# Optimization experiments

Hardware: AMD Instinct MI355X
Metric: run time of the kernel (lower is better)

The kernel has to match this reference:

```python
import jax, jax.numpy as jnp
from jax import lax
import numpy as np

D_MODEL = 1024
BATCH = 16
SEQ = 256
DEPTH = 2
DEC_BATCH = 4
DEC_SEQ = 2048
PAST_LEN = 512

GRID_W = 64
HEAD_DIM = 64
H_A = 8
KVH_A = 2
H_B = 4
H_C = 4
WINDOW = 128
BLOCK = 128
NA_ROWS = 8
NA_COLS = 16
ROPE_BASE = 10000.0
N_EXPERTS = 16
CAPACITY_FACTOR = 2
D_FF = 1024
LN_EPS = 1e-6


F32 = jnp.float32


def _split_sizes():
    qa, kva = H_A * HEAD_DIM, KVH_A * HEAD_DIM
    b, c = H_B * HEAD_DIM, H_C * HEAD_DIM
    return [qa, kva, kva, b, b, b, c, c, c, c]


def _layernorm(x, g, b):
    xf = x.astype(F32)
    mu = xf.mean(-1, keepdims=True)
    var = jnp.square(xf - mu).mean(-1, keepdims=True)
    return ((xf - mu) * lax.rsqrt(var + LN_EPS) * g.astype(F32) + b.astype(F32)).astype(x.dtype)


def _modulation(cond, w, b):
    m = jax.nn.silu(cond) @ w + b
    return [p[:, None, :] for p in jnp.split(m, 6, axis=-1)]


def _project(h, w_in):
    bsz, L = h.shape[:2]
    pts = np.cumsum(_split_sizes())[:-1].tolist()
    qa, ka, va, qb, kb, vb, qc, kc, vc, gc = jnp.split(h @ w_in, pts, axis=-1)
    hd = lambda t, n: t.reshape(bsz, L, n, HEAD_DIM)
    return (hd(qa, H_A), hd(ka, KVH_A), hd(va, KVH_A), hd(qb, H_B), hd(kb, H_B), hd(vb, H_B),
            hd(qc, H_C), hd(kc, H_C), hd(vc, H_C), gc)


def _axial_rope(x):
    L = x.shape[1]
    t = np.arange(L)
    row, col = t // GRID_W, t % GRID_W
    half = HEAD_DIM // 2
    inv = 1.0 / (ROPE_BASE ** (np.arange(0, half, 2) / half))

    def rot(xp, pos):
        ang = jnp.asarray(pos[:, None] * inv[None, :], F32)
        cos, sin = jnp.cos(ang)[None, :, None, :], jnp.sin(ang)[None, :, None, :]
        x1, x2 = jnp.split(xp.astype(F32), 2, axis=-1)
        return jnp.concatenate([x1 * cos - x2 * sin, x1 * sin + x2 * cos], -1)

    xr, xc = jnp.split(x, 2, axis=-1)
    return jnp.concatenate([rot(xr, row), rot(xc, col)], -1).astype(x.dtype)


def _to_blocks(x):
    bsz, L = x.shape[:2]
    return jnp.moveaxis(x.reshape(bsz, L // BLOCK, BLOCK, *x.shape[2:]), 1, 0)


def _from_blocks(x):
    x = jnp.moveaxis(x, 0, 1)
    return x.reshape(x.shape[0], -1, *x.shape[3:])


def _gqa_attn(q, k, v, mask=None, sink=None):
    bsz, Q, H, d = q.shape
    kvh = k.shape[2]
    g = H // kvh
    qg = q.reshape(bsz, Q, kvh, g, d)
    s = jnp.einsum('bqhgd,bkhd->bhgqk', qg, k).astype(F32) * (d ** -0.5)
    if mask is not None:
        s = jnp.where(mask, s, -jnp.inf)
    m = s.max(-1, keepdims=True)
    if sink is not None:
        sk = sink.astype(F32).reshape(kvh, g, 1, 1)
        m = jnp.maximum(m, sk)
    p = jnp.exp(s - m)
    den = p.sum(-1, keepdims=True)
    if sink is not None:
        den = den + jnp.exp(sk - m)
    o = jnp.einsum('bhgqk,bkhd->bqhgd', (p / den).astype(v.dtype), v)
    return o.reshape(bsz, Q, H, d)


def _ctx_attn(q, k, v, sink=None):
    out = lax.map(lambda qb: _gqa_attn(qb, k, v, None, sink), _to_blocks(q))
    return _from_blocks(out)


def _window_attn_latent(q, k, v, kc, vc, sink):
    bsz, L = q.shape[:2]
    nb = L // BLOCK
    Lc = kc.shape[1]

    def windows(t):
        tb = jnp.pad(t, [(0, 0), (BLOCK, BLOCK), (0, 0), (0, 0)]).reshape(bsz, nb + 2, BLOCK, *t.shape[2:])
        return jnp.moveaxis(jnp.concatenate([tb[:, :-2], tb[:, 1:-1], tb[:, 2:]], axis=2), 1, 0)

    qi = np.arange(nb)[:, None, None] * BLOCK + np.arange(BLOCK)[None, :, None]
    kj = np.arange(nb)[:, None, None] * BLOCK - BLOCK + np.arange(3 * BLOCK)[None, None, :]
    band = (np.abs(qi - kj) <= WINDOW) & (kj >= 0) & (kj < L)
    full = jnp.asarray(np.concatenate([band, np.ones((nb, BLOCK, Lc), bool)], -1))

    def blk(args):
        qb, kb, vb, mb = args
        return _gqa_attn(qb, jnp.concatenate([kb, kc], 1), jnp.concatenate([vb, vc], 1), mb, sink)

    out = lax.map(blk, (_to_blocks(q), windows(k), windows(v), full))
    return _from_blocks(out)


def _na_indices(L):
    rows = L // GRID_W
    kh, kw = min(NA_ROWS, rows), min(NA_COLS, GRID_W)
    t = np.arange(L)
    r, c = t // GRID_W, t % GRID_W
    rs = np.clip(r - kh // 2, 0, rows - kh)
    cs = np.clip(c - kw // 2, 0, GRID_W - kw)
    kr = rs[:, None, None] + np.arange(kh)[None, :, None]
    kc = cs[:, None, None] + np.arange(kw)[None, None, :]
    kr, kc = np.broadcast_arrays(kr, kc)
    idx = (kr * GRID_W + kc).reshape(L, kh * kw)
    dr = (kr - r[:, None, None]).reshape(L, -1) + NA_ROWS - 1
    dc = (kc - c[:, None, None]).reshape(L, -1) + NA_COLS - 1
    return idx, dr, dc


def _na_latent(q, k, v, kc, vc, rpb):
    bsz, L, H, d = q.shape
    nb = L // BLOCK
    idx, dr, dc = _na_indices(L)
    K = idx.shape[1]
    bias = jnp.moveaxis(rpb[:, dr, dc].reshape(H, nb, BLOCK, K), 1, 0)
    scale = d ** -0.5

    def blk(args):
        qb, ib, bb = args
        kn, vn = k[:, ib], v[:, ib]
        s_nb = jnp.einsum('bqhd,bqkhd->bhqk', qb, kn).astype(F32) * scale + bb.astype(F32)
        s_cx = jnp.einsum('bqhd,bkhd->bhqk', qb, kc).astype(F32) * scale
        p = jax.nn.softmax(jnp.concatenate([s_nb, s_cx], -1), axis=-1).astype(v.dtype)
        return (jnp.einsum('bhqk,bqkhd->bqhd', p[..., :K], vn)
                + jnp.einsum('bhqk,bkhd->bqhd', p[..., K:], vc))

    out = lax.map(blk, (_to_blocks(q), jnp.asarray(idx.reshape(nb, BLOCK, K), jnp.int32), bias))
    return _from_blocks(out)


def _retention_dir(q, k, v, log_gamma, s0):
    j = np.arange(BLOCK).astype(np.float32)
    rel = j[:, None] - j[None, :]
    lg = log_gamma.astype(F32)
    dmat = jnp.where(jnp.asarray(rel >= 0), jnp.exp(lg[:, None, None] * np.maximum(rel, 0.0)), 0.0)
    xi = jnp.exp(lg[None, :] * (j[:, None] + 1.0))
    zeta = jnp.exp(lg[None, :] * (BLOCK - 1.0 - j)[:, None])
    g_chunk = jnp.exp(lg * BLOCK)

    def step(S, args):
        qc, kc, vc = args
        inner = jnp.einsum('bhij,bjhe->bihe', jnp.einsum('bihd,bjhd->bhij', qc, kc) * dmat, vc)
        cross = jnp.einsum('bihd,bhde->bihe', qc, S) * xi[None, :, :, None]
        S = S * g_chunk[None, :, None, None] + jnp.einsum('bjhd,bjhe->bhde', kc * zeta[None, :, :, None], vc)
        return S, inner + cross

    S, out = lax.scan(step, s0.astype(F32), (_to_blocks(q), _to_blocks(k), _to_blocks(v)))
    return _from_blocks(out), S


def _retention(q, k, v, lg, s0_f, s0_b):
    qf, kf, vf = q.astype(F32), k.astype(F32) * (HEAD_DIM ** -0.5), v.astype(F32)
    of, sf = _retention_dir(qf, kf, vf, lg[0], s0_f)
    ob, sb = _retention_dir(qf[:, ::-1], kf[:, ::-1], vf[:, ::-1], lg[1], s0_b)
    return of + ob[:, ::-1], sf, sb


def _retention_out(o, g, gn_w):
    mu = o.mean(-1, keepdims=True)
    var = jnp.square(o - mu).mean(-1, keepdims=True)
    on = ((o - mu) * lax.rsqrt(var + LN_EPS)).reshape(*g.shape) * gn_w.astype(F32)
    return (jax.nn.silu(g.astype(F32)) * on).astype(g.dtype)


def _mixer_context(h, w_in, w_out, sink, lg, gn_w):
    bsz, L = h.shape[:2]
    qa, ka, va, qb, kb, vb, qc, kc, vc, gc = _project(h, w_in)
    oa = _ctx_attn(qa, ka, va, sink)
    ob = _ctx_attn(qb, kb, vb)
    z = jnp.zeros((bsz, H_C, HEAD_DIM, HEAD_DIM), F32)
    oc, sf, sb = _retention(qc, kc, vc, lg, z, z)
    cat = jnp.concatenate([oa.reshape(bsz, L, -1), ob.reshape(bsz, L, -1), _retention_out(oc, gc, gn_w)], -1)
    return cat @ w_out, (ka, va, kb, vb, jnp.stack([sf, sb], 1))


def _mixer_latent(h, cak, cav, cbk, cbv, cst, w_in, w_out, sink, rpb, lg, gn_w):
    bsz, L = h.shape[:2]
    qa, ka, va, qb, kb, vb, qc, kc, vc, gc = _project(h, w_in)
    oa = _window_attn_latent(_axial_rope(qa), _axial_rope(ka), va, cak, cav, sink)
    ob = _na_latent(qb, kb, vb, cbk, cbv, rpb)
    oc, _, _ = _retention(qc, kc, vc, lg, cst[:, 0], cst[:, 1])
    cat = jnp.concatenate([oa.reshape(bsz, L, -1), ob.reshape(bsz, L, -1), _retention_out(oc, gc, gn_w)], -1)
    return cat @ w_out


def _expert_choice(h, w_router, w_gate_up, w_down):
    n = h.shape[1]
    cap = CAPACITY_FACTOR * n // N_EXPERTS
    aff = jax.nn.softmax((h @ w_router).astype(F32), axis=-1)
    gate, idx = lax.top_k(jnp.swapaxes(aff, 1, 2), cap)

    def per_request(hb, ib, gb):
        xe = hb[ib]
        a, b = jnp.split(jnp.einsum('ecd,edf->ecf', xe, w_gate_up), 2, axis=-1)
        ye = jnp.einsum('ecf,efd->ecd', jax.nn.silu(a) * b, w_down) * gb[..., None].astype(hb.dtype)
        return jnp.zeros_like(hb).at[ib.reshape(-1)].add(ye.reshape(-1, hb.shape[-1]))

    return jax.vmap(per_request)(h, idx, gate)


def setup_inputs(seed: int = 0) -> dict:
    key = jax.random.key(seed)
    ks = jax.random.split(key, 26)
    beta = (8 * DEPTH) ** -0.25
    d_in = sum(_split_sizes())
    nrm = lambda k, shape, s=1.0: jax.random.normal(k, shape, F32) * s
    dec0 = jnp.asarray(np.log(-np.log(1.0 - 2.0 ** (-5.0 - np.arange(H_C)))), F32)
    return {
        "x_prompt": nrm(ks[0], (BATCH, SEQ, D_MODEL)),
        "x_sample": nrm(ks[1], (DEC_BATCH, DEC_SEQ, D_MODEL)),
        "cache_attn_a_k": nrm(ks[2], (DEC_BATCH, DEPTH, PAST_LEN, KVH_A, HEAD_DIM)),
        "cache_attn_a_v": nrm(ks[3], (DEC_BATCH, DEPTH, PAST_LEN, KVH_A, HEAD_DIM)),
        "cache_attn_b_k": nrm(ks[4], (DEC_BATCH, DEPTH, PAST_LEN, H_B, HEAD_DIM)),
        "cache_attn_b_v": nrm(ks[5], (DEC_BATCH, DEPTH, PAST_LEN, H_B, HEAD_DIM)),
        "state_ret": nrm(ks[6], (DEC_BATCH, DEPTH, 2, H_C, HEAD_DIM, HEAD_DIM)),
        "c": nrm(ks[7], (DEC_BATCH, D_MODEL)),
        "c_ctx": nrm(ks[8], (D_MODEL,)),
        "w_ada": nrm(ks[9], (DEPTH, D_MODEL, 6 * D_MODEL), 0.5 * D_MODEL ** -0.5),
        "b_ada": nrm(ks[10], (DEPTH, 6 * D_MODEL), 0.01),
        "w_in": nrm(ks[11], (DEPTH, D_MODEL, d_in), D_MODEL ** -0.5),
        "w_out": nrm(ks[12], (DEPTH, D_MODEL, D_MODEL), beta * D_MODEL ** -0.5),
        "attn_sink": nrm(ks[13], (DEPTH, H_A), 0.5),
        "na_rpb": nrm(ks[14], (DEPTH, H_B, 2 * NA_ROWS - 1, 2 * NA_COLS - 1), 0.5),
        "ret_decay": jnp.broadcast_to(dec0, (DEPTH, 2, H_C)) + nrm(ks[15], (DEPTH, 2, H_C), 0.05),
        "ret_gn": 1.0 + nrm(ks[16], (DEPTH, H_C * HEAD_DIM), 0.02),
        "ln1_g": 1.0 + nrm(ks[17], (DEPTH, D_MODEL), 0.02),
        "ln1_b": nrm(ks[18], (DEPTH, D_MODEL), 0.01),
        "ln2_g": 1.0 + nrm(ks[19], (DEPTH, D_MODEL), 0.02),
        "ln2_b": nrm(ks[20], (DEPTH, D_MODEL), 0.01),
# ... rest of the reference not shown
```

## Files before the change

kernel.hip:

```cpp
#include <hip/hip_runtime.h>
#include <hip/hip_cooperative_groups.h>
#include <cstdio>
namespace cg = cooperative_groups;

#define DI __device__ __forceinline__
typedef short bf16x8 __attribute__((ext_vector_type(8)));
typedef float f32x16 __attribute__((ext_vector_type(16)));
typedef __bf16 bf2_t __attribute__((ext_vector_type(2)));
typedef float f2_t __attribute__((ext_vector_type(2)));
typedef unsigned short u16;
typedef unsigned u32x4 __attribute__((ext_vector_type(4)));
typedef float f32x4 __attribute__((ext_vector_type(4)));
typedef float f32x2 __attribute__((ext_vector_type(2)));

#define MFMA(a, b, c) __builtin_amdgcn_mfma_f32_32x32x16_bf16((a), (b), (c), 0, 0, 0)

#define PROBE 0
constexpr int NTOK = 12288;
constexpr int NCTX = 4096;
constexpr int DM = 1024;
constexpr int DIN = 2560;
constexpr int LDT = 72;
constexpr int LDT2 = 136;
constexpr int NROWS_E = 1536;
constexpr float NEG = -1e30f;
constexpr float ALPHA = 1.41421356237f;

constexpr size_t OFF_AK = 12582912, OFF_AV = 13631488, OFF_BK = 14680064, OFF_BV = 16777216, OFF_ST = 18874368;

struct Params {
  const float *x_prompt, *x_sample, *cak, *cav, *cbk, *cbv, *state, *c, *c_ctx, *w_ada, *b_ada, *w_in, *w_out, *sink, *rpb,
      *decay, *gn, *ln1g, *ln1b, *ln2g, *ln2b, *w_router, *w_gu, *w_down;
  float* out;
  float *MOD, *ROPE, *X, *PRE, *KVS, *AFF, *SELGATE;
  int* SELTOK;
  u16 *QKV, *CAT, *H2, *ACT;
  u16* YE;
  int* INV;
  unsigned* BAR;
  long never;
};

DI unsigned pack2(float a, float b) {
  f2_t v = {a, b};
  bf2_t r = __builtin_convertvector(v, bf2_t);
  return __builtin_bit_cast(unsigned, r);
}
DI int otid() { int x = threadIdx.x; asm volatile("" : "+v"(x)); return x; }
DI float bflo(unsigned u) { return __uint_as_float(u << 16); }
DI float bfhi(unsigned u) { return __uint_as_float(u & 0xffff0000u); }
DI int crow(int i, int h) { return (i & 3) + 8 * (i >> 2) + 4 * h; }
DI float silu(float x) { return x / (1.f + __expf(-x)); }
DI float wave_sum(float v) {
#pragma unroll
  for (int o = 32; o >= 1; o >>= 1) v += __shfl_xor(v, o);
  return v;
}
DI bf16x8 mk8(unsigned a, unsigned b, unsigned c, unsigned d) {
  uint4 u = {a, b, c, d};
  return __builtin_bit_cast(bf16x8, u);
}


#define XB_TMO 128
#define XB_XCNT(j) (256 + 64 * (j))
#define XB_XSUB(j) (1280 + 64 * (j))
#define XB_XGEN(j) (2304 + 64 * (j))
#define XB_TOP 3328
#define XB_TOPGEN 3392
#define XCD_BAR_WORDS 3456
#define XB_SPIN_CAP (1u << 20)
DI unsigned xb_ld(unsigned* p) { return __hip_atomic_load(p, __ATOMIC_RELAXED, __HIP_MEMORY_SCOPE_AGENT); }
DI unsigned xb_add(unsigned* p, unsigned v) { return __hip_atomic_fetch_add(p, v, __ATOMIC_RELAXED, __HIP_MEMORY_SCOPE_AGENT); }
DI unsigned xb_xcc_id() { return (unsigned)__builtin_amdgcn_s_getreg((3 << 11) | 20) & 0xFu; }
#define XB_SPIN(cond, bar)                                                            \
  do {                                                                                \
    unsigned _sp = 0;                                                                 \
    while (cond) {                                                                    \
      __builtin_amdgcn_s_sleep(1);                                                    \
      if ((++_sp & 255u) == 0u) {                                                     \
        if (xb_ld(&(bar)[XB_TMO])) break;                                             \
        if (_sp > XB_SPIN_CAP) { atomicAdd(&(bar)[XB_TMO], 1u); break; }              \
      }                                                                               \
    }                                                                                 \
  } while (0)
struct GBar { unsigned* bar; unsigned x, nloc, nx; };
DI void gbar_complete(unsigned* bar, unsigned x, unsigned& nloc, unsigned& nx) {
  const unsigned G = gridDim.x;
  unsigned sum, cnt, mine, sp = 0u;
  for (;;) {
    sum = 0u; cnt = 0u; mine = 0u;
#pragma unroll
    for (unsigned j = 0; j < 16; ++j) {
      const unsigned c = xb_ld(&bar[XB_XCNT(j)]);
      sum += c; cnt += (c > 0u) ? 1u : 0u; mine = (j == x) ? c : mine;
    }
    if (sum == G) break;
    __builtin_amdgcn_s_sleep(1);
    if ((++sp & 255u) == 0u) {
      if (xb_ld(&bar[XB_TMO])) break;
      if (sp > XB_SPIN_CAP) { atomicAdd(&bar[XB_TMO], 1u); break; }
    }
  }
  nloc = mine > 0u ? mine : 1u;
  nx = cnt > 0u ? cnt : 1u;
}
DI void gbar(GBar& b) {
  asm volatile("s_waitcnt vmcnt(0)" ::: "memory");
  __syncthreads();
  if (threadIdx.x == 0) {
    unsigned* bar = b.bar;
    __builtin_amdgcn_s_waitcnt(0);
    if (b.nloc == 0u) gbar_complete(bar, b.x, b.nloc, b.nx);
    const unsigned nloc = b.nloc, nx = b.nx;
    const unsigned old = xb_add(&bar[XB_XSUB(b.x)], 1u);
    const unsigned gen = old / nloc;
    if (old + 1u == (gen + 1u) * nloc) {
      __builtin_amdgcn_fence(__ATOMIC_RELEASE, "agent");
      asm volatile("s_waitcnt vmcnt(0)" ::: "memory");
// ... 192 lines not shown
  {                                                                                      \
    bf16x8 fa0[2], fb0[4];                                                               \
    G_FRAG(fa0, fb0, SA, SBB, 0);                                                        \
    SB();                                                                                \
    G_MFMA(fa0, fb0);                                                                    \
    SB();                                                                                \
    G_FRAG(fa0, fb0, SA, SBB, 1);                                                        \
    SB();                                                                                \
    G_MFMA(fa0, fb0);                                                                    \
    SB();                                                                                \
  }

  G_LOAD(0);
  __syncthreads();
#pragma unroll 1
  for (int s = s0; s < s_end; s += s_step) {
    f32x16 acc[2][4];
#pragma unroll
    for (int a = 0; a < 2; ++a)
#pragma unroll
      for (int b = 0; b < 4; ++b)
#pragma unroll
        for (int i = 0; i < 16; ++i) acc[a][b][i] = 0.f;
    const int sn = s + s_step;
    const bool has_next = sn < s_end;
    const u16 *n0 = apb0, *n1 = apb1, *n2 = apb2, *n3 = apb3;
    const float* nbp = bp;
    if (has_next) setup(sn, a_r0, a_c, b_n4, b_kq, n0, n1, n2, n3, nbp);
#pragma unroll 1
    for (int kt = 0; kt < 32; kt += 2) {
      G_STAGE(sA0, sB0);
      __syncthreads();
      G_LOAD(kt + 1);
      G_COMPUTE(sA0, sB0);
      G_STAGE(sA1, sB1);
      __syncthreads();
      {
        int kn = kt + 2;
        if (kt == 30) { apb0 = n0; apb1 = n1; apb2 = n2; apb3 = n3; bp = nbp; kn = 0; }
        G_LOAD(kn);
      }
      G_COMPUTE(sA1, sB1);
    }
    epi(s, acc, w, r, h);
  }
  __syncthreads();
#undef G_LOAD
#undef G_STAGE
#undef G_COMPUTE
#undef G_FRAG
#undef G_MFMA
}

DI void load4x4(const void* base, int stride, bool isf32, int rq, int c4, float v[4][4]) {
  if (isf32) {
#pragma unroll
    for (int i = 0; i < 4; ++i) {
      const float4 x = *(const float4*)((const float*)base + (size_t)(4 * rq + i) * stride + 4 * c4);
      v[i][0] = x.x; v[i][1] = x.y; v[i][2] = x.z; v[i][3] = x.w;
    }
  } else {
#pragma unroll
    for (int i = 0; i < 4; ++i) {
      const uint2 x = *(const uint2*)((const u16*)base + (size_t)(4 * rq + i) * stride + 4 * c4);
      v[i][0] = bflo(x.x); v[i][1] = bfhi(x.x); v[i][2] = bflo(x.y); v[i][3] = bfhi(x.y);
    }
  }
}
DI void store_n(u16* dst, int ld, int row0, int rq, int c4, const float v[4][4]) {
#pragma unroll
  for (int i = 0; i < 4; ++i) {
    uint2 pk = {pack2(v[i][0], v[i][1]), pack2(v[i][2], v[i][3])};
    *(uint2*)&dst[(row0 + 4 * rq + i) * ld + 4 * c4] = pk;
  }
}
DI void store_t(u16* dst, int ld, int col0, int rq, int c4, const float v[4][4], const float s[4]) {
#pragma unroll
  for (int j = 0; j < 4; ++j) {
    uint2 pk = {pack2(v[0][j] * s[0], v[1][j] * s[1]), pack2(v[2][j] * s[2], v[3][j] * s[3])};
    *(uint2*)&dst[(4 * c4 + j) * ld + col0 + 4 * rq] = pk;
  }
}

template <class TileSrc, class BiasF, class TMode>
DI void attn_core(char* smem, const u16* qbase, int ntiles, TileSrc src, BiasF biasf, TMode tmode, float m_init, bool has_sink, u16* obase) {
  u16* sK = (u16*)smem;
  u16* sVT = sK + 64 * LDT;
  const int tid = otid(), lane = tid & 63, w = tid >> 6, r = lane & 31, h = lane >> 5;
  const int rq = tid >> 4, c4 = tid & 15;
  const int ql = w * 32 + r;
  bf16x8 qf[4];
#pragma unroll
  for (int ks = 0; ks < 4; ++ks) qf[ks] = *(const bf16x8*)(qbase + (size_t)ql * DIN + ks * 16 + 8 * h);
  f32x16 O[2];
#pragma unroll
  for (int d = 0; d < 2; ++d)
#pragma unroll
    for (int i = 0; i < 16; ++i) O[d][i] = 0.f;
  float m = m_init, lsum = (has_sink && h == 0) ? 1.f : 0.f;
  const float one4[4] = {1.f, 1.f, 1.f, 1.f};

  u32x4 kraw[4], vraw[4];
#pragma unroll
  for (int i = 0; i < 4; ++i) { kraw[i] = (u32x4){0u, 0u, 0u, 0u}; vraw[i] = (u32x4){0u, 0u, 0u, 0u}; }
  bool cur_f32 = false, nxt_f32 = false;
  int j = 0;
  {
    const void *kp = nullptr, *vp = nullptr;
    int stride = 0;
    while (j < ntiles && !src(j, kp, vp, stride, nxt_f32)) ++j;
    if (j < ntiles) {
      if (nxt_f32) {
#pragma unroll
        for (int i = 0; i < 4; ++i) {
          kraw[i] = *(const u32x4*)((const float*)kp + (size_t)(4 * rq + i) * stride + 4 * c4);
          vraw[i] = *(const u32x4*)((const float*)vp + (size_t)(4 * rq + i) * stride + 4 * c4);
        }
      } else {
#pragma unroll
        for (int i = 0; i < 4; ++i) {
          const uint2 a = *(const uint2*)((const u16*)kp + (size_t)(4 * rq + i) * stride + 4 * c4);
          const uint2 c = *(const uint2*)((const u16*)vp + (size_t)(4 * rq + i) * stride + 4 * c4);
          kraw[i].x = a.x; kraw[i].y = a.y; vraw[i].x = c.x; vraw[i].y = c.y;
        }
      }
    }
  }
#pragma unroll 1
  while (j < ntiles) {
    cur_f32 = nxt_f32;
    __syncthreads();
    {
      float v[4][4];
#pragma unroll
      for (int i = 0; i < 4; ++i) {
        if (cur_f32) { v[i][0] = __uint_as_float(kraw[i].x); v[i][1] = __uint_as_float(kraw[i].y); v[i][2] = __uint_as_float(kraw[i].z); v[i][3] = __uint_as_float(kraw[i].w); }
        else { v[i][0] = bflo(kraw[i].x); v[i][1] = bfhi(kraw[i].x); v[i][2] = bflo(kraw[i].y); v[i][3] = bfhi(kraw[i].y); }
      }
      store_n(sK, LDT, 0, rq, c4, v);
#pragma unroll
      for (int i = 0; i < 4; ++i) {
        if (cur_f32) { v[i][0] = __uint_as_float(vraw[i].x); v[i][1] = __uint_as_float(vraw[i].y); v[i][2] = __uint_as_float(vraw[i].z); v[i][3] = __uint_as_float(vraw[i].w); }
        else { v[i][0] = bflo(vraw[i].x); v[i][1] = bfhi(vraw[i].x); v[i][2] = bflo(vraw[i].y); v[i][3] = bfhi(vraw[i].y); }
      }
      store_t(sVT, LDT, 0, rq, c4, v, one4);
    }
    __syncthreads();
    const int jc = j;
    {
      const void *kp = nullptr, *vp = nullptr;
      int stride = 0;
      ++j;
      while (j < ntiles && !src(j, kp, vp, stride, nxt_f32)) ++j;
      if (j < ntiles) {
        if (nxt_f32) {
#pragma unroll
          for (int i = 0; i < 4; ++i) {
            kraw[i] = *(const u32x4*)((const float*)kp + (size_t)(4 * rq + i) * stride + 4 * c4);
            vraw[i] = *(const u32x4*)((const float*)vp + (size_t)(4 * rq + i) * stride + 4 * c4);
          }
        } else {
#pragma unroll
          for (int i = 0; i < 4; ++i) {
            const uint2 a = *(const uint2*)((const u16*)kp + (size_t)(4 * rq + i) * stride + 4 * c4);
            const uint2 c = *(const uint2*)((const u16*)vp + (size_t)(4 * rq + i) * stride + 4 * c4);
            kraw[i].x = a.x; kraw[i].y = a.y; vraw[i].x = c.x; vraw[i].y = c.y;
          }
        }
      }
    }
    const int mode = tmode(jc, w);
    if (mode != 2) {
      f32x16 S[2];
#pragma unroll
      for (int mt = 0; mt < 2; ++mt)
#pragma unroll
        for (int i = 0; i < 16; ++i) S[mt][i] = 0.f;
#pragma unroll
      for (int ks = 0; ks < 4; ++ks)
#pragma unroll
        for (int mt = 0; mt < 2; ++mt) {
          const bf16x8 kf = *(const bf16x8*)&sK[(mt * 32 + r) * LDT + ks * 16 + 8 * h];
          S[mt] = MFMA(kf, qf[ks], S[mt]);
        }
      const float C2 = 0.125f * 1.44269504f;
      float mx = NEG;
      if (mode == 1) {
#pragma unroll
        for (int mt = 0; mt < 2; ++mt)
#pragma unroll
          for (int i = 0; i < 16; ++i) {
            const float s = S[mt][i] * C2 + biasf(jc, mt * 32 + crow(i, h), ql);
            S[mt][i] = s;
            mx = fmaxf(mx, s);
          }
      } else {
#pragma unroll
        for (int mt = 0; mt < 2; ++mt)
#pragma unroll
          for (int i = 0; i < 16; ++i) {
            const float s = S[mt][i] * C2;
            S[mt][i] = s;
            mx = fmaxf(mx, s);
          }
      }
      mx = fmaxf(mx, __shfl_xor(mx, 32));
      const float mn = fmaxf(m, mx);
      if (__any(mn > m)) {
        const float alpha = __builtin_amdgcn_exp2f(m - mn);
        m = mn;
        lsum *= alpha;
#pragma unroll
        for (int d = 0; d < 2; ++d)
#pragma unroll
          for (int i = 0; i < 16; ++i) O[d][i] *= alpha;
      }
      float ps = 0.f;
#pragma unroll
      for (int mt = 0; mt < 2; ++mt)
#pragma unroll
        for (int i = 0; i < 16; ++i) {
          const float pv = __builtin_amdgcn_exp2f(S[mt][i] - m);
          S[mt][i] = pv;
          ps += pv;
        }
      lsum += ps;
#pragma unroll
      for (int mt = 0; mt < 2; ++mt)
#pragma unroll
        for (int s = 0; s < 2; ++s) {
          const bf16x8 pf = mk8(pack2(S[mt][8 * s + 0], S[mt][8 * s + 1]), pack2(S[mt][8 * s + 2], S[mt][8 * s + 3]),
                                pack2(S[mt][8 * s + 4], S[mt][8 * s + 5]), pack2(S[mt][8 * s + 6], S[mt][8 * s + 7]));
#pragma unroll
          for (int d = 0; d < 2; ++d) {
            const u16* vrow = &sVT[(d * 32 + r) * LDT + mt * 32 + 16 * s + 4 * h];
            const uint2 lo = *(const uint2*)vrow;
            const uint2 hi = *(const uint2*)(vrow + 8);
            O[d] = MFMA(mk8(lo.x, lo.y, hi.x, hi.y), pf, O[d]);
          }
        }
    }
  }
  const float l = lsum + __shfl_xor(lsum, 32);
  const float inv = 1.f / l;
#pragma unroll
  for (int d = 0; d < 2; ++d)
#pragma unroll
    for (int g = 0; g < 4; ++g) {
      uint2 pk = {pack2(O[d][4 * g + 0] * inv, O[d][4 * g + 1] * inv), pack2(O[d][4 * g + 2] * inv, O[d][4 * g + 3] * inv)};
      *(uint2*)(obase + (size_t)ql * DM + d * 32 + 8 * g + 4 * h) = pk;
    }
}

DI void phase0(const Params& p, char* smem) {
  const int tid = otid();
  if (blockIdx.x == 0) {
    for (int idx = tid; idx < 1024; idx += 256) {
      const int pos = idx >> 4, j = idx & 15;
      const double inv = 1.0 / pow(10000.0, (double)j / 16.0);
      const float ang = (float)((double)pos * inv);
      p.ROPE[idx] = cosf(ang);
      p.ROPE[1024 + idx] = sinf(ang);
    }
  }
  float* scond = (float*)smem;
  for (int item = blockIdx.x; item < 768; item += gridDim.x) {
    const int l = item / 384, ks = (item / 24) % 16, jb = item % 24;
    __syncthreads();
    for (int idx = tid; idx < 320; idx += 256) {
      const int c = idx / 64, k = ks * 64 + (idx & 63);
      const float v = (c == 0) ? p.c_ctx[k] : p.c[(c - 1) * DM + k];
      scond[idx] = silu(v);
    }
    __syncthreads();
    const int j = jb * 256 + tid;
    const float* wp = p.w_ada + ((size_t)l * DM + ks * 64) * 6144 + j;
    float a[5] = {0.f, 0.f, 0.f, 0.f, 0.f};
#pragma unroll 8
    for (int k = 0; k < 64; ++k) {
      const float wv = wp[(size_t)k * 6144];
#pragma unroll
      for (int c = 0; c < 5; ++c) a[c] += scond[c * 64 + k] * wv;
    }
    const float bias = (ks == 0) ? p.b_ada[l * 6144 + j] : 0.f;
#pragma unroll
    for (int c = 0; c < 5; ++c) unsafeAtomicAdd(&p.MOD[(l * 5 + c) * 6144 + j], a[c] + bias);
  }
}

DI int cond_of(int T) { return T < NCTX ? 0 : 1 + ((T - NCTX) >> 11); }

DI void phase0b(const Params& p) {
  const int tid = otid(), lane = tid & 63, w = tid >> 6;
  for (int T = blockIdx.x * 4 + w; T < NTOK; T += gridDim.x * 4) {
    const float* mod = p.MOD + (size_t)cond_of(T) * 6144;
    const float* xr = (T < NCTX) ? (p.x_prompt + (size_t)T * DM) : (p.x_sample + (size_t)(T - NCTX) * DM);
#pragma unroll
    for (int i = 0; i < 4; ++i) {
      const int k = 256 * i + 4 * lane;
      const float4 x = *(const float4*)(xr + k);
      const float4 sc = *(const float4*)(mod + 1024 + k), sh = *(const float4*)(mod + k);
      uint2 pk = {pack2(x.x * (1.f + sc.x) + sh.x, x.y * (1.f + sc.y) + sh.y), pack2(x.z * (1.f + sc.z) + sh.z, x.w * (1.f + sc.w) + sh.w)};
      *(uint2*)(p.H2 + (size_t)T * DM + k) = pk;
    }
  }
}

DI void phase1(const Params& p, char* smem, int l) {
  const float* W = p.w_in + (size_t)l * DM * DIN;
  const int xcd = blockIdx.x & 7, nloc = gridDim.x >> 3;
  auto setup = [&](int s, int ar0, int ac, int n4, int kq, const u16*& q0, const u16*& q1, const u16*& q2, const u16*& q3, const float*& bp) {
    const int tm = 6 * xcd + s % 6, tn = s / 6;
    const u16* ab = p.H2 + ((size_t)tm * 256 + ar0) * DM + ac;
    q0 = ab; q1 = ab + 64 * DM; q2 = ab + 128 * DM; q3 = ab + 192 * DM;
    bp = W + tn * 128 + 4 * n4 + (size_t)(kq * 4) * DIN;
  };
  auto epi = [&](int s, f32x16(&acc)[2][4], int w, int r, int h) {
    int hq = h;
    asm volatile("" : "+v"(hq));
    const int tm = 6 * xcd + s % 6, tn = s / 6;
    const int m0 = tm * 256, n0 = tn * 128;
    const bool lat = m0 >= NCTX;
    const bool rope = lat && (n0 < 640);
    const int n = n0 + 4 * r;
    const int q = (r >> 2) & 3;
#pragma unroll
    for (int mt = 0; mt < 2; ++mt)
#pragma unroll
    for (int i = 0; i < 16; ++i) {
      const int T = m0 + w * 64 + mt * 32 + crow(i, hq);
      float v0 = acc[mt][0][i], v1 = acc[mt][1][i], v2 = acc[mt][2][i], v3 = acc[mt][3][i];
      if (rope) {
        const int t = (T - NCTX) & 2047;
        const int pos = (q < 2) ? (t >> 6) : (t & 63);
        const int jf = 4 * (r & 3);
        const float4 cs = *(const float4*)(p.ROPE + pos * 16 + jf), sn = *(const float4*)(p.ROPE + 1024 + pos * 16 + jf);
        const float o0 = __shfl_xor(v0, 4), o1 = __shfl_xor(v1, 4), o2 = __shfl_xor(v2, 4), o3 = __shfl_xor(v3, 4);
        if (q & 1) { v0 = o0 * sn.x + v0 * cs.x; v1 = o1 * sn.y + v1 * cs.y; v2 = o2 * sn.z + v2 * cs.z; v3 = o3 * sn.w + v3 * cs.w; }
        else { v0 = v0 * cs.x - o0 * sn.x; v1 = v1 * cs.y - o1 * sn.y; v2 = v2 * cs.z - o2 * sn.z; v3 = v3 * cs.w - o3 * sn.w; }
      }
      uint2 pk = {pack2(v0, v1), pack2(v2, v3)};
      *(uint2*)(p.QKV + (size_t)T * DIN + n) = pk;
      if (!lat) {
        const int b = T >> 8, t = T & 255;
        const float4 vv = {v0, v1, v2, v3};
        if (n0 == 512) *(float4*)(p.out + OFF_AK + ((size_t)(b * 2 + l) * 256 + t) * 128 + (n - 512)) = vv;
        else if (n0 == 640) *(float4*)(p.out + OFF_AV + ((size_t)(b * 2 + l) * 256 + t) * 128 + (n - 640)) = vv;
        else if (n0 == 1024 || n0 == 1152) *(float4*)(p.out + OFF_BK + ((size_t)(b * 2 + l) * 256 + t) * 256 + (n - 1024)) = vv;
        else if (n0 == 1280 || n0 == 1408) *(float4*)(p.out + OFF_BV + ((size_t)(b * 2 + l) * 256 + t) * 256 + (n - 1280)) = vv;
      }
      if ((i & 3) == 3) __builtin_amdgcn_sched_barrier(0);
    }
  };
  gemm_phase<true>(smem, blockIdx.x >> 3, 120, nloc, setup, DIN, epi);
}

DI float ret_lg(const Params& p, int l, int dir, int head) { return -__expf(p.decay[(l * 2 + dir) * 4 + head]); }

DI size_t kvs_slot(int req, int head, int dir, int c) { return ((size_t)((req * 4 + head) * 2 + dir) * 16 + c) * 4096; }

DI void retkv_item(const Params& p, char* smem, int l, int req, int head, int c) {
  u16* sKTf = (u16*)smem;
  u16* sKTb = sKTf + 64 * LDT2;
  u16* sVT = sKTb + 64 * LDT2;
  const int tid = otid(), lane = tid & 63, w = tid >> 6, r = lane & 31, h = lane >> 5;
  const int rq = tid >> 4, c4 = tid & 15;
  const int T0 = (req < 16 ? req * 256 : NCTX + (req - 16) * 2048) + c * 128;
  const float lgf = ret_lg(p, l, 0, head), lgb = ret_lg(p, l, 1, head);
  const float one4[4] = {1.f, 1.f, 1.f, 1.f};
  __syncthreads();
#pragma unroll
  for (int half = 0; half < 2; ++half) {
    float v[4][4];
    float sf[4], sb[4];
#pragma unroll
    for (int i = 0; i < 4; ++i) {
      const int j = half * 64 + 4 * rq + i;
      sf[i] = 0.125f * __expf(lgf * (float)(127 - j));
      sb[i] = 0.125f * __expf(lgb * (float)j);
    }
    load4x4(p.QKV + (size_t)(T0 + half * 64) * DIN + 1792 + head * 64, DIN, false, rq, c4, v);
    store_t(sKTf, LDT2, half * 64, rq, c4, v, sf);
    store_t(sKTb, LDT2, half * 64, rq, c4, v, sb);
    load4x4(p.QKV + (size_t)(T0 + half * 64) * DIN + 2048 + head * 64, DIN, false, rq, c4, v);
    store_t(sVT, LDT2, half * 64, rq, c4, v, one4);
  }
  __syncthreads();
  const int dir = w >> 1, mt = w & 1;
  const u16* sKT = dir ? sKTb : sKTf;
  f32x16 acc[2];
#pragma unroll
  for (int nt = 0; nt < 2; ++nt)
#pragma unroll
    for (int i = 0; i < 16; ++i) acc[nt][i] = 0.f;
#pragma unroll
  for (int ks = 0; ks < 8; ++ks) {
    const bf16x8 fa = *(const bf16x8*)&sKT[(mt * 32 + r) * LDT2 + ks * 16 + 8 * h];
#pragma unroll
    for (int nt = 0; nt < 2; ++nt) {
      const bf16x8 fb = *(const bf16x8*)&sVT[(nt * 32 + r) * LDT2 + ks * 16 + 8 * h];
      acc[nt] = MFMA(fa, fb, acc[nt]);
    }
  }
  float* dst = p.KVS + kvs_slot(req, head, dir, c);
#pragma unroll
  for (int nt = 0; nt < 2; ++nt)
#pragma unroll
    for (int i = 0; i < 16; ++i) dst[(mt * 32 + crow(i, h)) * 64 + nt * 32 + r] = acc[nt][i];
}

DI void phase2(const Params& p, char* smem, int l) {
  const int tid = otid();
  for (int item = blockIdx.x; item < 1536; item += gridDim.x) {
    if (item < 512) {
      const int b = item >> 7, head = (item >> 4) & 7, qb = item & 15, kvh = head >> 2;
      const int T0 = NCTX + b * 2048 + qb * 128;
      const float* ck = p.cak + ((size_t)(b * 2 + l) * 512) * 128 + kvh * 64;
      const float* cv = p.cav + ((size_t)(b * 2 + l) * 512) * 128 + kvh * 64;
      auto src = [&](int j, const void*& kp, const void*& vp, int& stride, bool& isf32) -> bool {
        if (j < 8) {
          kp = ck + (size_t)j * 64 * 128; vp = cv + (size_t)j * 64 * 128; stride = 128; isf32 = true;
          return true;
        }
        const int jj = j - 8, kb = qb - 1 + (jj >> 1);
        if (kb < 0 || kb >= 16) return false;
        const int Tk = NCTX + b * 2048 + kb * 128 + (jj & 1) * 64;
        kp = p.QKV + (size_t)Tk * DIN + 512 + kvh * 64; vp = p.QKV + (size_t)Tk * DIN + 640 + kvh * 64; stride = DIN; isf32 = false;
        return true;
      };
      auto biasf = [&](int j, int key, int ql) -> float {
        if (j < 8) return 0.f;
        const int jj = j - 8;
        const int kj = (qb - 1 + (jj >> 1)) * 128 + (jj & 1) * 64 + key;
        const int qi = qb * 128 + ql;
        const int d = qi - kj;
        return (d <= 128 && d >= -128) ? 0.f : NEG;
      };
      auto tmode = [&](int j, int w) -> int {
        if (j < 8) return 0;
        const int jj = j - 8;
        const int k0 = (qb - 1 + (jj >> 1)) * 128 + (jj & 1) * 64, q0w = qb * 128 + w * 32;
        if (k0 - (q0w + 31) > 128 || q0w - (k0 + 63) > 128) return 2;
        if ((q0w + 31) - k0 <= 128 && (k0 + 63) - q0w <= 128) return 0;
        return 1;
      };
      attn_core(smem, p.QKV + (size_t)T0 * DIN + head * 64, 14, src, biasf, tmode, p.sink[l * 8 + head] * 1.44269504f, true,
                p.CAT + (size_t)T0 * DM + head * 64);
    } else if (item < 768) {
      const int it = item - 512;
      const int b = it >> 6, head = (it >> 4) & 3, qb = it & 15;
      const int T0 = NCTX + b * 2048 + qb * 128;
      float* srpb = (float*)(smem + 2 * 64 * LDT * 2);
      __syncthreads();
      for (int idx = tid; idx < 465; idx += 256) srpb[idx] = p.rpb[(size_t)(l * 4 + head) * 465 + idx] * 1.44269504f;
      const int r0 = 2 * qb;
      const int rmin = min(max(r0 - 4, 0), 24), rmax = min(max(r0 + 1 - 4, 0), 24) + 7;
      const float* ck = p.cbk + ((size_t)(b * 2 + l) * 512) * 256 + head * 64;
      const float* cv = p.cbv + ((size_t)(b * 2 + l) * 512) * 256 + head * 64;
      auto src = [&](int j, const void*& kp, const void*& vp, int& stride, bool& isf32) -> bool {
        if (j < 8) {
          kp = ck + (size_t)j * 64 * 256; vp = cv + (size_t)j * 64 * 256; stride = 256; isf32 = true;
          return true;
        }
        const int Tk = NCTX + b * 2048 + (rmin + j - 8) * 64;
        kp = p.QKV + (size_t)Tk * DIN + 1024 + head * 64; vp = p.QKV + (size_t)Tk * DIN + 1280 + head * 64; stride = DIN; isf32 = false;
        return true;
      };
      auto biasf = [&](int j, int key, int ql) -> float {
        if (j < 8) return 0.f;
        const int kr = rmin + j - 8, kc = key;
        const int qr = r0 + (ql >> 6), qc = ql & 63;
        const int rs = min(max(qr - 4, 0), 24), cs = min(max(qc - 8, 0), 48);
        const bool ok = (kr >= rs) && (kr < rs + 8) && (kc >= cs) && (kc < cs + 16);
        const int bi = ok ? ((kr - qr + 7) * 31 + (kc - qc + 15)) : 0;
        const float bv = srpb[bi];
        return ok ? bv : NEG;
      };
      auto tmode = [&](int j, int w) -> int {
        if (j < 8) return 0;
        const int kr = rmin + j - 8, qr = r0 + (w >> 1);
        const int rs = min(max(qr - 4, 0), 24);
        return (kr >= rs && kr < rs + 8) ? 1 : 2;
      };
      attn_core(smem, p.QKV + (size_t)T0 * DIN + 768 + head * 64, 8 + (rmax - rmin + 1), src, biasf, tmode, NEG, false,
                p.CAT + (size_t)T0 * DM + 512 + head * 64);
    } else if (item < 1152) {
      const int it = item - 768;
      if (it < 256) retkv_item(p, smem, l, 16 + (it >> 6), (it >> 4) & 3, it & 15);
      else { const int i2 = it - 256; retkv_item(p, smem, l, i2 >> 3, (i2 >> 1) & 3, i2 & 1); }
    } else if (item < 1408) {
      const int it = item - 1152;
      const int b = it >> 4, head = (it >> 1) & 7, qh = it & 1, kvh = head >> 2;
      const int T0 = b * 256 + qh * 128;
      auto src = [&](int j, const void*& kp, const void*& vp, int& stride, bool& isf32) -> bool {
        const int Tk = b * 256 + j * 64;
        kp = p.QKV + (size_t)Tk * DIN + 512 + kvh * 64; vp = p.QKV + (size_t)Tk * DIN + 640 + kvh * 64; stride = DIN; isf32 = false;
        return true;
      };
      auto biasf = [&](int, int, int) -> float { return 0.f; };
      auto tmode = [&](int, int) -> int { return 0; };
      attn_core(smem, p.QKV + (size_t)T0 * DIN + head * 64, 4, src, biasf, tmode, p.sink[l * 8 + head] * 1.44269504f, true,
                p.CAT + (size_t)T0 * DM + head * 64);
    } else {
      const int it = item - 1408;
      const int b = it >> 3, head = (it >> 1) & 3, qh = it & 1;
      const int T0 = b * 256 + qh * 128;
      auto src = [&](int j, const void*& kp, const void*& vp, int& stride, bool& isf32) -> bool {
        const int Tk = b * 256 + j * 64;
        kp = p.QKV + (size_t)Tk * DIN + 1024 + head * 64; vp = p.QKV + (size_t)Tk * DIN + 1280 + head * 64; stride = DIN; isf32 = false;
        return true;
      };
      auto biasf = [&](int, int, int) -> float { return 0.f; };
      auto tmode = [&](int, int) -> int { return 0; };
      attn_core(smem, p.QKV + (size_t)T0 * DIN + 768 + head * 64, 4, src, biasf, tmode, NEG, false,
                p.CAT + (size_t)T0 * DM + 512 + head * 64);
    }
  }
}

DI void phase2c(const Params& p, char* smem, int l) {
  u16* sK = (u16*)smem;
  u16* sVT = sK + 128 * LDT;
  u16* sSTf = sVT + 64 * LDT2;
  u16* sSTb = sSTf + 64 * LDT;
  const int tid = otid(), lane = tid & 63, w = tid >> 6, r = lane & 31, h = lane >> 5;
  const int rq = tid >> 4, c4 = tid & 15;
  const float one4[4] = {1.f, 1.f, 1.f, 1.f};
  for (int item = blockIdx.x; item < 384; item += gridDim.x) {
    int req, head, c, nc;
    if (item < 256) { req = 16 + (item >> 6); head = (item >> 4) & 3; c = item & 15; nc = 16; }
    else { const int i2 = item - 256; req = i2 >> 3; head = (i2 >> 1) & 3; c = i2 & 1; nc = 2; }
    const bool lat = req >= 16;
    const int T0 = (lat ? NCTX + (req - 16) * 2048 : req * 256) + c * 128;
    const float lgf = ret_lg(p, l, 0, head), lgb = ret_lg(p, l, 1, head);
    const float gf = __expf(lgf * 128.f), gb = __expf(lgb * 128.f);
    __syncthreads();
    {
      const int d = tid >> 2, e0 = (tid & 3) * 16;
#pragma unroll
      for (int dir = 0; dir < 2; ++dir) {
        float s[16];
#pragma unroll
        for (int q = 0; q < 16; ++q) s[q] = 0.f;
        const float g = dir ? gb : gf;
        if (lat) {
          const float* s0 = p.state + ((size_t)(((req - 16) * 2 + l) * 2 + dir) * 4 + head) * 4096 + d * 64 + e0;
#pragma unroll
          for (int q = 0; q < 16; q += 4) {
            const float4 x = *(const float4*)(s0 + q);
            s[q] = x.x; s[q + 1] = x.y; s[q + 2] = x.z; s[q + 3] = x.w;
          }
        }
        const int nsteps = dir ? (nc - 1 - c) : c;
        for (int st = 0; st < nsteps; ++st) {
          const int cc = dir ? (nc - 1 - st) : st;
          const float* kv = p.KVS + kvs_slot(req, head, dir, cc) + d * 64 + e0;
#pragma unroll
          for (int q = 0; q < 16; q += 4) {
            const float4 x = *(const float4*)(kv + q);
            s[q] = s[q] * g + x.x; s[q + 1] = s[q + 1] * g + x.y; s[q + 2] = s[q + 2] * g + x.z; s[q + 3] = s[q + 3] * g + x.w;
          }
        }
        u16* sST = dir ? sSTb : sSTf;
#pragma unroll
        for (int q = 0; q < 16; ++q) sST[(e0 + q) * LDT + d] = (u16)(pack2(s[q], 0.f) & 0xffffu);
        if (!lat && c == 0) {
          const float* k0 = p.KVS + kvs_slot(req, head, dir, 0) + d * 64 + e0;
          const float* k1 = p.KVS + kvs_slot(req, head, dir, 1) + d * 64 + e0;
          float* o = p.out + OFF_ST + ((size_t)((req * 2 + l) * 2 + dir) * 4 + head) * 4096 + d * 64 + e0;
#pragma unroll
          for (int q = 0; q < 16; ++q) o[q] = dir ? (gb * k1[q] + k0[q]) : (gf * k0[q] + k1[q]);
        }
      }
    }
#pragma unroll
    for (int half = 0; half < 2; ++half) {
      float v[4][4];
      load4x4(p.QKV + (size_t)(T0 + half * 64) * DIN + 1792 + head * 64, DIN, false, rq, c4, v);
      store_n(sK, LDT, half * 64, rq, c4, v);
      load4x4(p.QKV + (size_t)(T0 + half * 64) * DIN + 2048 + head * 64, DIN, false, rq, c4, v);
      store_t(sVT, LDT2, half * 64, rq, c4, v, one4);
    }
    __syncthreads();
    const int qi = w * 32 + r;
    const u16* qrow = p.QKV + (size_t)(T0 + qi) * DIN + 1536 + head * 64;
    uint4 qraw[4];
#pragma unroll
    for (int ks = 0; ks < 4; ++ks) qraw[ks] = *(const uint4*)(qrow + ks * 16 + 8 * h);
    f32x16 O[2];
#pragma unroll
    for (int d = 0; d < 2; ++d)
#pragma unroll
// ... 420 lines not shown
        *(uint2*)(p.H2 + (size_t)T * DM + k) = pk;
      }
    }
  }
}

constexpr int kDynLds = 73728;
__global__ void __launch_bounds__(256, 2) mega(Params p) {
  extern __shared__ __attribute__((aligned(16))) char smem[];
  cg::grid_group grid = cg::this_grid();
  if (p.never) grid.sync();
  GBar gb;
  gb.bar = p.BAR; gb.x = xb_xcc_id(); gb.nloc = 0u; gb.nx = 0u;
  if (threadIdx.x == 0) (void)xb_add(&p.BAR[XB_XCNT(gb.x)], 1u);
  phase0(p, smem);
  gbar(gb);
  phase0b(p);
  gbar(gb);
#pragma unroll 1
  for (int l = 0; l < 2; ++l) {
    const float* xc = (l == 0) ? p.x_prompt : p.X;
    const float* xl = (l == 0) ? p.x_sample : (p.X + (size_t)NCTX * DM);
    phase1(p, smem, l);
    gbar(gb);
    if (PROBE == 1) { phase1(p, smem, l); gbar(gb); }
    phase2(p, smem, l);
    gbar(gb);
    if (PROBE == 3) { phase2(p, smem, l); gbar(gb); }
    phase2c(p, smem, l);
    gbar(gb);
    if (PROBE == 3) { phase2c(p, smem, l); gbar(gb); }
    phase3(p, smem, l, xc, xl);
    gbar(gb);
    if (PROBE == 1) { phase3(p, smem, l, xc, xl); gbar(gb); }
    phase4(p, smem, l, xc, xl);
    gbar(gb);
    phase5(p, smem);
    gbar(gb);
    phase6(p, smem, l);
    gbar(gb);
    if (PROBE == 1) { phase6(p, smem, l); gbar(gb); }
    phase7(p, smem, l, p.YE);
    gbar(gb);
    phase8(p, l, (l == 1) ? p.out : p.X, l == 0);
    if (l == 0) gbar(gb);
  }
}

extern "C" void kernel_launch(void* const* d_in, const int* in_sizes, int n_in, void* d_out, int out_size, void* d_ws,
                              size_t ws_size, hipStream_t stream) {
  static int grid_blocks = 0;
  if (!grid_blocks) {
    int dev = 0, cus = 0, per_cu = 0;
    hipGetDevice(&dev);
    hipDeviceGetAttribute(&cus, hipDeviceAttributeMultiprocessorCount, dev);
    hipFuncSetAttribute((const void*)mega, hipFuncAttributeMaxDynamicSharedMemorySize, kDynLds);
    hipOccupancyMaxActiveBlocksPerMultiprocessor(&per_cu, mega, 256, kDynLds);
    if (per_cu > 2) per_cu = 2;
    if (per_cu < 1) per_cu = 1;
    grid_blocks = cus * per_cu;
  }
  Params p{};
  const float** pf = (const float**)&p;
  for (int i = 0; i < 24; ++i) pf[i] = (const float*)d_in[i];
  p.out = (float*)d_out;
  char* ws = (char*)d_ws;
  size_t off = 0;
  auto take = [&](size_t bytes) { char* q = ws + off; off += (bytes + 255) & ~(size_t)255; return q; };
  p.MOD = (float*)take(2 * 5 * 6144 * 4);
  p.BAR = (unsigned*)take(XCD_BAR_WORDS * 4);
  p.ROPE = (float*)take(2048 * 4);
  p.X = (float*)take((size_t)NTOK * DM * 4);
  p.PRE = (float*)take((size_t)NTOK * DM * 4);
  p.KVS = (float*)take((size_t)20 * 4 * 2 * 16 * 4096 * 4);
  p.AFF = (float*)take((size_t)NTOK * 16 * 4);
  p.SELGATE = (float*)take((size_t)16 * NROWS_E * 4);
  p.SELTOK = (int*)take((size_t)16 * NROWS_E * 4);
  p.QKV = (u16*)take((size_t)NTOK * DIN * 2);
  p.CAT = (u16*)take((size_t)NTOK * DM * 2);
  p.H2 = (u16*)take((size_t)NTOK * DM * 2);
  p.ACT = (u16*)take((size_t)16 * NROWS_E * DM * 2);
  p.YE = (u16*)take((size_t)16 * NROWS_E * DM * 2);
  p.INV = (int*)take((size_t)NTOK * 16 * 4);
  p.never = 0;
  hipMemsetAsync(p.MOD, 0, (size_t)((char*)p.BAR - (char*)p.MOD) + XCD_BAR_WORDS * 4, stream);
  void* args[] = {&p};
  hipError_t e = hipLaunchCooperativeKernel((void*)mega, dim3(grid_blocks), dim3(256), args, kDynLds, stream);
  if (e != hipSuccess) fprintf(stderr, "cooperative launch failed: %s (grid %d)\n", hipGetErrorString(e), grid_blocks);
}
```

Baseline: 1.468 ms.

## Pre-convert KV caches to bf16, double-buffer attention tile loads, swizzle V^T

```diff
diff --git a/kernel.hip b/kernel.hip
--- a/kernel.hip
+++ b/kernel.hip
@@ -34,7 +34,7 @@
   float* out;
   float *MOD, *ROPE, *X, *PRE, *KVS, *AFF, *SELGATE;
   int* SELTOK;
-  u16 *QKV, *CAT, *H2, *ACT;
+  u16 *QKV, *CAT, *H2, *ACT, *CAK, *CAV, *CBK, *CBV;
   u16* YE;
   int* INV;
   unsigned* BAR;
@@ -393,6 +393,28 @@
   }
 }
 
+DI void attn_load(const u16* kp, const u16* vp, int stride, int rq, int c4, uint2 (&k)[4], uint2 (&v)[4]) {
+#pragma unroll
+  for (int i = 0; i < 4; ++i) {
+    k[i] = *(const uint2*)(kp + (size_t)(4 * rq + i) * stride + 4 * c4);
+    v[i] = *(const uint2*)(vp + (size_t)(4 * rq + i) * stride + 4 * c4);
+  }
+}
+DI void attn_stage(u16* sK, u16* sVT, int rq, int c4, const uint2 (&k)[4], const uint2 (&v)[4]) {
+#pragma unroll
+  for (int i = 0; i < 4; ++i) *(uint2*)&sK[(4 * rq + i) * LDT + 4 * c4] = k[i];
+  uint2 t0, t1, t2, t3;
+  t0.x = (v[0].x & 0xffffu) | (v[1].x << 16);          t0.y = (v[2].x & 0xffffu) | (v[3].x << 16);
+  t1.x = (v[0].x >> 16) | (v[1].x & 0xffff0000u);      t1.y = (v[2].x >> 16) | (v[3].x & 0xffff0000u);
+  t2.x = (v[0].y & 0xffffu) | (v[1].y << 16);          t2.y = (v[2].y & 0xffffu) | (v[3].y << 16);
+  t3.x = (v[0].y >> 16) | (v[1].y & 0xffff0000u);      t3.y = (v[2].y >> 16) | (v[3].y & 0xffff0000u);
+  const int qs = 4 * (rq ^ ((c4 >> 1) & 7));
+  *(uint2*)&sVT[(4 * c4 + 0) * LDT + qs] = t0;
+  *(uint2*)&sVT[(4 * c4 + 1) * LDT + qs] = t1;
+  *(uint2*)&sVT[(4 * c4 + 2) * LDT + qs] = t2;
+  *(uint2*)&sVT[(4 * c4 + 3) * LDT + qs] = t3;
+}
+
 template <class TileSrc, class BiasF, class TMode>
 DI void attn_core(char* smem, const u16* qbase, int ntiles, TileSrc src, BiasF biasf, TMode tmode, float m_init, bool has_sink, u16* obase) {
   u16* sK = (u16*)smem;
@@ -409,77 +431,12 @@
 #pragma unroll
     for (int i = 0; i < 16; ++i) O[d][i] = 0.f;
   float m = m_init, lsum = (has_sink && h == 0) ? 1.f : 0.f;
-  const float one4[4] = {1.f, 1.f, 1.f, 1.f};
-
-  u32x4 kraw[4], vraw[4];
-#pragma unroll
-  for (int i = 0; i < 4; ++i) { kraw[i] = (u32x4){0u, 0u, 0u, 0u}; vraw[i] = (u32x4){0u, 0u, 0u, 0u}; }
-  bool cur_f32 = false, nxt_f32 = false;
-  int j = 0;
-  {
-    const void *kp = nullptr, *vp = nullptr;
-    int stride = 0;
-    while (j < ntiles && !src(j, kp, vp, stride, nxt_f32)) ++j;
-    if (j < ntiles) {
-      if (nxt_f32) {
-#pragma unroll
-        for (int i = 0; i < 4; ++i) {
-          kraw[i] = *(const u32x4*)((const float*)kp + (size_t)(4 * rq + i) * stride + 4 * c4);
-          vraw[i] = *(const u32x4*)((const float*)vp + (size_t)(4 * rq + i) * stride + 4 * c4);
-        }
-      } else {
-#pragma unroll
-        for (int i = 0; i < 4; ++i) {
-          const uint2 a = *(const uint2*)((const u16*)kp + (size_t)(4 * rq + i) * stride + 4 * c4);
-          const uint2 c = *(const uint2*)((const u16*)vp + (size_t)(4 * rq + i) * stride + 4 * c4);
-          kraw[i].x = a.x; kraw[i].y = a.y; vraw[i].x = c.x; vraw[i].y = c.y;
-        }
-      }
-    }
-  }
-#pragma unroll 1
-  while (j < ntiles) {
-    cur_f32 = nxt_f32;
-    __syncthreads();
-    {
-      float v[4][4];
-#pragma unroll
-      for (int i = 0; i < 4; ++i) {
-        if (cur_f32) { v[i][0] = __uint_as_float(kraw[i].x); v[i][1] = __uint_as_float(kraw[i].y); v[i][2] = __uint_as_float(kraw[i].z); v[i][3] = __uint_as_float(kraw[i].w); }
-        else { v[i][0] = bflo(kraw[i].x); v[i][1] = bfhi(kraw[i].x); v[i][2] = bflo(kraw[i].y); v[i][3] = bfhi(kraw[i].y); }
-      }
-      store_n(sK, LDT, 0, rq, c4, v);
-#pragma unroll
-      for (int i = 0; i < 4; ++i) {
-        if (cur_f32) { v[i][0] = __uint_as_float(vraw[i].x); v[i][1] = __uint_as_float(vraw[i].y); v[i][2] = __uint_as_float(vraw[i].z); v[i][3] = __uint_as_float(vraw[i].w); }
-        else { v[i][0] = bflo(vraw[i].x); v[i][1] = bfhi(vraw[i].x); v[i][2] = bflo(vraw[i].y); v[i][3] = bfhi(vraw[i].y); }
-      }
-      store_t(sVT, LDT, 0, rq, c4, v, one4);
-    }
-    __syncthreads();
-    const int jc = j;
-    {
-      const void *kp = nullptr, *vp = nullptr;
-      int stride = 0;
-      ++j;
-      while (j < ntiles && !src(j, kp, vp, stride, nxt_f32)) ++j;
-      if (j < ntiles) {
-        if (nxt_f32) {
-#pragma unroll
-          for (int i = 0; i < 4; ++i) {
-            kraw[i] = *(const u32x4*)((const float*)kp + (size_t)(4 * rq + i) * stride + 4 * c4);
-            vraw[i] = *(const u32x4*)((const float*)vp + (size_t)(4 * rq + i) * stride + 4 * c4);
-          }
-        } else {
-#pragma unroll
-          for (int i = 0; i < 4; ++i) {
-            const uint2 a = *(const uint2*)((const u16*)kp + (size_t)(4 * rq + i) * stride + 4 * c4);
-            const uint2 c = *(const uint2*)((const u16*)vp + (size_t)(4 * rq + i) * stride + 4 * c4);
-            kraw[i].x = a.x; kraw[i].y = a.y; vraw[i].x = c.x; vraw[i].y = c.y;
-          }
-        }
-      }
-    }
+
+  auto nextv = [&](int j, const u16*& kp, const u16*& vp, int& stride) -> int {
+    while (j < ntiles && !src(j, kp, vp, stride)) ++j;
+    return j;
+  };
+  auto compute = [&](int jc) {
     const int mode = tmode(jc, w);
     if (mode != 2) {
       f32x16 S[2];
@@ -544,12 +501,46 @@
                                 pack2(S[mt][8 * s + 4], S[mt][8 * s + 5]), pack2(S[mt][8 * s + 6], S[mt][8 * s + 7]));
 #pragma unroll
           for (int d = 0; d < 2; ++d) {
-            const u16* vrow = &sVT[(d * 32 + r) * LDT + mt * 32 + 16 * s + 4 * h];
-            const uint2 lo = *(const uint2*)vrow;
-            const uint2 hi = *(const uint2*)(vrow + 8);
+            const int sw = (d * 4 + (r >> 3)) & 7, q = mt * 8 + 4 * s + h;
+            const u16* vrow = &sVT[(d * 32 + r) * LDT];
+            const uint2 lo = *(const uint2*)(vrow + 4 * (q ^ sw));
+            const uint2 hi = *(const uint2*)(vrow + 4 * ((q + 2) ^ sw));
             O[d] = MFMA(mk8(lo.x, lo.y, hi.x, hi.y), pf, O[d]);
           }
         }
+    }
+  };
+
+  uint2 kA[4], vA[4], kB[4], vB[4];
+#pragma unroll
+  for (int i = 0; i < 4; ++i) { kA[i] = make_uint2(0u, 0u); vA[i] = kA[i]; kB[i] = kA[i]; vB[i] = kA[i]; }
+  const u16 *kp = nullptr, *vp = nullptr;
+  int stride = 0;
+  int jA = nextv(0, kp, vp, stride);
+  if (jA < ntiles) attn_load(kp, vp, stride, rq, c4, kA, vA);
+  int jB = nextv(jA + 1, kp, vp, stride);
+  if (jB < ntiles) attn_load(kp, vp, stride, rq, c4, kB, vB);
+#pragma unroll 1
+  for (;;) {
+    if (jA >= ntiles) break;
+    __syncthreads();
+    attn_stage(sK, sVT, rq, c4, kA, vA);
+    __syncthreads();
+    {
+      const int jc = jA;
+      jA = nextv(jB + 1, kp, vp, stride);
+      if (jA < ntiles) attn_load(kp, vp, stride, rq, c4, kA, vA);
+      compute(jc);
+    }
+    if (jB >= ntiles) break;
+    __syncthreads();
+    attn_stage(sK, sVT, rq, c4, kB, vB);
+    __syncthreads();
+    {
+      const int jc = jB;
+      jB = nextv(jA + 1, kp, vp, stride);
+      if (jB < ntiles) attn_load(kp, vp, stride, rq, c4, kB, vB);
+      compute(jc);
     }
   }
   const float l = lsum + __shfl_xor(lsum, 32);
@@ -601,8 +592,22 @@
 
 DI int cond_of(int T) { return T < NCTX ? 0 : 1 + ((T - NCTX) >> 11); }
 
+DI void cvt_f32_bf16(const float* s, u16* d, int n4, int gtid, int gsz) {
+  for (int i = gtid; i < n4; i += gsz) {
+    const float4 x = *(const float4*)(s + (size_t)i * 4);
+    uint2 pk = {pack2(x.x, x.y), pack2(x.z, x.w)};
+    *(uint2*)(d + (size_t)i * 4) = pk;
+  }
+}
 DI void phase0b(const Params& p) {
   const int tid = otid(), lane = tid & 63, w = tid >> 6;
+  {
+    const int gtid = blockIdx.x * 256 + tid, gsz = gridDim.x * 256;
+    cvt_f32_bf16(p.cak, p.CAK, 4 * 2 * 512 * 128 / 4, gtid, gsz);
+    cvt_f32_bf16(p.cav, p.CAV, 4 * 2 * 512 * 128 / 4, gtid, gsz);
+    cvt_f32_bf16(p.cbk, p.CBK, 4 * 2 * 512 * 256 / 4, gtid, gsz);
+    cvt_f32_bf16(p.cbv, p.CBV, 4 * 2 * 512 * 256 / 4, gtid, gsz);
+  }
   for (int T = blockIdx.x * 4 + w; T < NTOK; T += gridDim.x * 4) {
     const float* mod = p.MOD + (size_t)cond_of(T) * 6144;
     const float* xr = (T < NCTX) ? (p.x_prompt + (size_t)T * DM) : (p.x_sample + (size_t)(T - NCTX) * DM);
@@ -726,17 +731,17 @@
     if (item < 512) {
       const int b = item >> 7, head = (item >> 4) & 7, qb = item & 15, kvh = head >> 2;
       const int T0 = NCTX + b * 2048 + qb * 128;
-      const float* ck = p.cak + ((size_t)(b * 2 + l) * 512) * 128 + kvh * 64;
-      const float* cv = p.cav + ((size_t)(b * 2 + l) * 512) * 128 + kvh * 64;
-      auto src = [&](int j, const void*& kp, const void*& vp, int& stride, bool& isf32) -> bool {
+      const u16* ck = p.CAK + ((size_t)(b * 2 + l) * 512) * 128 + kvh * 64;
+      const u16* cv = p.CAV + ((size_t)(b * 2 + l) * 512) * 128 + kvh * 64;
+      auto src = [&](int j, const u16*& kp, const u16*& vp, int& stride) -> bool {
         if (j < 8) {
-          kp = ck + (size_t)j * 64 * 128; vp = cv + (size_t)j * 64 * 128; stride = 128; isf32 = true;
+          kp = ck + (size_t)j * 64 * 128; vp = cv + (size_t)j * 64 * 128; stride = 128;
           return true;
         }
         const int jj = j - 8, kb = qb - 1 + (jj >> 1);
         if (kb < 0 || kb >= 16) return false;
         const int Tk = NCTX + b * 2048 + kb * 128 + (jj & 1) * 64;
-        kp = p.QKV + (size_t)Tk * DIN + 512 + kvh * 64; vp = p.QKV + (size_t)Tk * DIN + 640 + kvh * 64; stride = DIN; isf32 = false;
+        kp = p.QKV + (size_t)Tk * DIN + 512 + kvh * 64; vp = p.QKV + (size_t)Tk * DIN + 640 + kvh * 64; stride = DIN;
         return true;
       };
       auto biasf = [&](int j, int key, int ql) -> float {
@@ -766,15 +771,15 @@
       for (int idx = tid; idx < 465; idx += 256) srpb[idx] = p.rpb[(size_t)(l * 4 + head) * 465 + idx] * 1.44269504f;
       const int r0 = 2 * qb;
       const int rmin = min(max(r0 - 4, 0), 24), rmax = min(max(r0 + 1 - 4, 0), 24) + 7;
-      const float* ck = p.cbk + ((size_t)(b * 2 + l) * 512) * 256 + head * 64;
-      const float* cv = p.cbv + ((size_t)(b * 2 + l) * 512) * 256 + head * 64;
-      auto src = [&](int j, const void*& kp, const void*& vp, int& stride, bool& isf32) -> bool {
+      const u16* ck = p.CBK + ((size_t)(b * 2 + l) * 512) * 256 + head * 64;
+      const u16* cv = p.CBV + ((size_t)(b * 2 + l) * 512) * 256 + head * 64;
+      auto src = [&](int j, const u16*& kp, const u16*& vp, int& stride) -> bool {
         if (j < 8) {
-          kp = ck + (size_t)j * 64 * 256; vp = cv + (size_t)j * 64 * 256; stride = 256; isf32 = true;
+          kp = ck + (size_t)j * 64 * 256; vp = cv + (size_t)j * 64 * 256; stride = 256;
           return true;
         }
         const int Tk = NCTX + b * 2048 + (rmin + j - 8) * 64;
-        kp = p.QKV + (size_t)Tk * DIN + 1024 + head * 64; vp = p.QKV + (size_t)Tk * DIN + 1280 + head * 64; stride = DIN; isf32 = false;
+        kp = p.QKV + (size_t)Tk * DIN + 1024 + head * 64; vp = p.QKV + (size_t)Tk * DIN + 1280 + head * 64; stride = DIN;
         return true;
       };
       auto biasf = [&](int j, int key, int ql) -> float {
@@ -803,9 +808,9 @@
       const int it = item - 1152;
       const int b = it >> 4, head = (it >> 1) & 7, qh = it & 1, kvh = head >> 2;
       const int T0 = b * 256 + qh * 128;
-      auto src = [&](int j, const void*& kp, const void*& vp, int& stride, bool& isf32) -> bool {
+      auto src = [&](int j, const u16*& kp, const u16*& vp, int& stride) -> bool {
         const int Tk = b * 256 + j * 64;
-        kp = p.QKV + (size_t)Tk * DIN + 512 + kvh * 64; vp = p.QKV + (size_t)Tk * DIN + 640 + kvh * 64; stride = DIN; isf32 = false;
+        kp = p.QKV + (size_t)Tk * DIN + 512 + kvh * 64; vp = p.QKV + (size_t)Tk * DIN + 640 + kvh * 64; stride = DIN;
         return true;
       };
       auto biasf = [&](int, int, int) -> float { return 0.f; };
@@ -816,9 +821,9 @@
       const int it = item - 1408;
       const int b = it >> 3, head = (it >> 1) & 3, qh = it & 1;
       const int T0 = b * 256 + qh * 128;
-      auto src = [&](int j, const void*& kp, const void*& vp, int& stride, bool& isf32) -> bool {
+      auto src = [&](int j, const u16*& kp, const u16*& vp, int& stride) -> bool {
         const int Tk = b * 256 + j * 64;
-        kp = p.QKV + (size_t)Tk * DIN + 1024 + head * 64; vp = p.QKV + (size_t)Tk * DIN + 1280 + head * 64; stride = DIN; isf32 = false;
+        kp = p.QKV + (size_t)Tk * DIN + 1024 + head * 64; vp = p.QKV + (size_t)Tk * DIN + 1280 + head * 64; stride = DIN;
         return true;
       };
       auto biasf = [&](int, int, int) -> float { return 0.f; };
@@ -1405,6 +1410,10 @@
   p.ACT = (u16*)take((size_t)16 * NROWS_E * DM * 2);
   p.YE = (u16*)take((size_t)16 * NROWS_E * DM * 2);
   p.INV = (int*)take((size_t)NTOK * 16 * 4);
+  p.CAK = (u16*)take((size_t)4 * 2 * 512 * 128 * 2);
+  p.CAV = (u16*)take((size_t)4 * 2 * 512 * 128 * 2);
+  p.CBK = (u16*)take((size_t)4 * 2 * 512 * 256 * 2);
+  p.CBV = (u16*)take((size_t)4 * 2 * 512 * 256 * 2);
   p.never = 0;
   hipMemsetAsync(p.MOD, 0, (size_t)((char*)p.BAR - (char*)p.MOD) + XCD_BAR_WORDS * 4, stream);
   void* args[] = {&p};
```

Result: no change. 1.441 ms (-1.8%).
